# Kernel optimization log

Measured on AMD Instinct MI355X. Metric: run time of the kernel, lower is better.

Reference implementation:

```python
"""Two layers of a parallel-branch hybrid decoder trunk (Griffin-style gated merge).

Per layer (pre-RMSNorm, plain residual adds):
  h = RMSNorm(x)
  one combined input projection of h whose columns are partitioned into
    [MLA q-compression | MLA kv-compression + decoupled rope key |
     SWA-GQA q | SWA-GQA k | SWA-GQA v | memory cross-attn q | 3 branch gates]
  branch A: multi-head latent attention (DeepSeek-V3), causal, decoupled rotary key
  branch B: sliding-window (128) GQA with learned per-head sinks (gpt-oss), banded
            blocks, T5 relative-position bias (table shared by both layers)
  branch C: cross-attention (4 heads) into 256 memory tokens
  y = sum_b sigmoid(gate_b(h)) * (o_b @ W_o_b);  x += y @ W_out
  x += SquaredReLU-MLP(RMSNorm(x))
Final RMSNorm.

Inputs: x (BATCH, SEQ, D_MODEL) f32, mem (BATCH, 256, D_MODEL) f32, parameters.
Output: (BATCH, SEQ, D_MODEL).
"""
import math
import jax, jax.numpy as jnp
from jax import lax

D_MODEL = 1024
BATCH = 1
SEQ = 16384
DEPTH = 2

MLA_HEADS = 8
MLA_Q_LORA = 256
MLA_KV_LORA = 128
MLA_NOPE = 64
MLA_ROPE = 32
MLA_V = 64
Q_BLOCK = 128
ROPE_THETA = 10000.0
SWA_HEADS = 8
SWA_KV_HEADS = 2
SWA_HD = 64
WINDOW = 128
BLOCK = 128
REL_BUCKETS = 32
REL_MAX_DIST = 128
MEM_LEN = 256
MEM_HEADS = 4
MEM_HD = 128
N_BRANCH = 3
D_FF = 4 * D_MODEL
EPS = 1e-6

IN_SIZES = (
    MLA_Q_LORA,
    MLA_KV_LORA + MLA_ROPE,
    SWA_HEADS * SWA_HD,
    SWA_KV_HEADS * SWA_HD,
    SWA_KV_HEADS * SWA_HD,
    MEM_HEADS * MEM_HD,
    N_BRANCH * D_MODEL,
)
IN_COLS = sum(IN_SIZES)


def rms_norm(x, g):
    x32 = x.astype(jnp.float32)
    y = x32 * lax.rsqrt(jnp.mean(x32 * x32, axis=-1, keepdims=True) + EPS)
    return y.astype(x.dtype) * g


def split_points():
    pts, acc = [], 0
    for s in IN_SIZES[:-1]:
        acc += s
        pts.append(acc)
    return pts


def rope_tables(seq):
    pos = jnp.arange(seq, dtype=jnp.float32)
    inv = 1.0 / (ROPE_THETA ** (jnp.arange(0, MLA_ROPE, 2, dtype=jnp.float32) / MLA_ROPE))
    ang = pos[:, None] * inv[None, :]
    return jnp.cos(ang), jnp.sin(ang)


def apply_rope(t, cos, sin):
    cos = cos.astype(t.dtype)
    sin = sin.astype(t.dtype)
    t1, t2 = jnp.split(t, 2, axis=-1)
    return jnp.concatenate([t1 * cos - t2 * sin, t2 * cos + t1 * sin], axis=-1)


def t5_bucket(dist):
    """Causal (unidirectional) T5 bucket of non-negative distance q-k."""
    n = jnp.maximum(dist, 0)
    max_exact = REL_BUCKETS // 2
    nf = jnp.maximum(n, 1).astype(jnp.float32)
    large = max_exact + (jnp.log(nf / max_exact) / math.log(REL_MAX_DIST / max_exact)
                         * (REL_BUCKETS - max_exact)).astype(jnp.int32)
    large = jnp.minimum(large, REL_BUCKETS - 1)
    return jnp.where(n < max_exact, n, large)


def mla_attention(q_nope, q_rope, k_nope, k_rope, v):
    """Causal MLA over 128-query blocks.
    q_nope (B,S,H,NOPE), q_rope (B,S,H,ROPE), k_nope (B,S,H,NOPE), k_rope (B,S,ROPE) shared,
    v (B,S,H,V) -> (B,S,H*V)."""
    B, S = q_nope.shape[0], q_nope.shape[1]
    nb = S // Q_BLOCK
    scale = (MLA_NOPE + MLA_ROPE) ** -0.5
    k_pos = jnp.arange(S)

    def to_blocks(t):
        return jnp.moveaxis(t.reshape(B, nb, Q_BLOCK, *t.shape[2:]), 1, 0)

    def one_block(args):
        qn, qr, i = args
        s = (jnp.einsum('bqhd,bkhd->bhqk', qn, k_nope)
             + jnp.einsum('bqhd,bkd->bhqk', qr, k_rope)).astype(jnp.float32) * scale
        q_pos = i * Q_BLOCK + jnp.arange(Q_BLOCK)
        s = jnp.where(k_pos[None, :] <= q_pos[:, None], s, -jnp.inf)
        p = jax.nn.softmax(s, axis=-1).astype(v.dtype)
        return jnp.einsum('bhqk,bkhd->bqhd', p, v)

    out = lax.map(one_block, (to_blocks(q_nope), to_blocks(q_rope), jnp.arange(nb)))
    return jnp.moveaxis(out, 0, 1).reshape(B, S, MLA_HEADS * MLA_V)


def swa_attention(q, k, v, rel_bias, sinks):
    """Sliding-window GQA with T5 bias and per-head sink logits, banded blocks.
    q (B,S,SWA_HEADS,HD), k/v (B,S,SWA_KV_HEADS,HD), rel_bias (BUCKETS,SWA_HEADS),
    sinks (SWA_HEADS,) -> (B,S,SWA_HEADS*HD)."""
    B, S = q.shape[0], q.shape[1]
    nb = S // BLOCK
    G, R = SWA_KV_HEADS, SWA_HEADS // SWA_KV_HEADS
    qb = q.reshape(B, nb, BLOCK, G, R, SWA_HD)
    kb = k.reshape(B, nb, BLOCK, G, SWA_HD)
    vb = v.reshape(B, nb, BLOCK, G, SWA_HD)

    def with_prev(t):
        prev = jnp.pad(t, ((0, 0), (1, 0), (0, 0), (0, 0), (0, 0)))[:, :-1]
        return jnp.concatenate([prev, t], axis=2)

    kk, vv = with_prev(kb), with_prev(vb)
    s = jnp.einsum('bnqgrd,bnkgd->bngrqk', qb, kk).astype(jnp.float32) * (SWA_HD ** -0.5)

    qi = jnp.arange(BLOCK)[:, None]
    kj = jnp.arange(2 * BLOCK)[None, :]
    dist = qi + BLOCK - kj
    bias = rel_bias.astype(jnp.float32)[t5_bucket(dist)]
    bias = jnp.transpose(bias, (2, 0, 1)).reshape(G, R, BLOCK, 2 * BLOCK)
    band = (dist >= 0) & (dist < WINDOW)
    has_prev = (jnp.arange(nb) > 0)[:, None, None] | (kj >= BLOCK)[None]
    valid = band[None] & has_prev
    s = jnp.where(valid[None, :, None, None], s + bias, -jnp.inf)

    sink = jnp.broadcast_to(sinks.astype(jnp.float32).reshape(1, 1, G, R, 1, 1),
                            s.shape[:-1] + (1,))
    p = jax.nn.softmax(jnp.concatenate([s, sink], axis=-1), axis=-1)[..., :-1].astype(v.dtype)
    o = jnp.einsum('bngrqk,bnkgd->bnqgrd', p, vv)
    return o.reshape(B, S, SWA_HEADS * SWA_HD)


def mem_attention(q, km, vm):
    """Cross-attention into memory tokens. q (B,S,Hm,Dm), km/vm (B,M,Hm,Dm) -> (B,S,Hm*Dm)."""
    B, S = q.shape[0], q.shape[1]
    s = jnp.einsum('bshd,bmhd->bhsm', q, km).astype(jnp.float32) * (MEM_HD ** -0.5)
    p = jax.nn.softmax(s, axis=-1).astype(vm.dtype)
    return jnp.einsum('bhsm,bmhd->bshd', p, vm).reshape(B, S, MEM_HEADS * MEM_HD)


def setup_inputs(seed: int = 0) -> dict:
    key = jax.random.key(seed)
    ks = jax.random.split(key, 24)

    def nrm(k, shape, scale):
        return jax.random.normal(k, shape, jnp.float32) * scale

    def gain(k, shape):
        return 1.0 + 0.02 * jax.random.normal(k, shape, jnp.float32)

    L, D = DEPTH, D_MODEL
    return {
        "x": nrm(ks[0], (BATCH, SEQ, D), 1.0),
        "mem": nrm(ks[1], (BATCH, MEM_LEN, D), 1.0),
        "rel_bias": nrm(ks[2], (REL_BUCKETS, SWA_HEADS), 0.5),
        "attn_norm": gain(ks[3], (L, D)),
        "mem_norm": gain(ks[4], (L, D)),
        "w_in": nrm(ks[5], (L, D, IN_COLS), D ** -0.5),
        "b_gate": nrm(ks[6], (L, N_BRANCH * D), 0.02),
        "mla_q_norm": gain(ks[7], (L, MLA_Q_LORA)),
        "w_uq": nrm(ks[8], (L, MLA_Q_LORA, MLA_HEADS * (MLA_NOPE + MLA_ROPE)), MLA_Q_LORA ** -0.5),
        "mla_kv_norm": gain(ks[9], (L, MLA_KV_LORA)),
        "w_ukv": nrm(ks[10], (L, MLA_KV_LORA, MLA_HEADS * (MLA_NOPE + MLA_V)), MLA_KV_LORA ** -0.5),
        "attn_sinks": nrm(ks[11], (L, SWA_HEADS), 0.5),
        "w_mem_kv": nrm(ks[12], (L, D, 2 * MEM_HEADS * MEM_HD), D ** -0.5),
        "w_o_mla": nrm(ks[13], (L, MLA_HEADS * MLA_V, D), (MLA_HEADS * MLA_V) ** -0.5),
        "w_o_swa": nrm(ks[14], (L, SWA_HEADS * SWA_HD, D), (SWA_HEADS * SWA_HD) ** -0.5),
        "w_o_mem": nrm(ks[15], (L, MEM_HEADS * MEM_HD, D), (MEM_HEADS * MEM_HD) ** -0.5),
        "w_out": nrm(ks[16], (L, D, D), D ** -0.5),
        "mlp_norm": gain(ks[17], (L, D)),
        "w_up": nrm(ks[18], (L, D, D_FF), D ** -0.5),
        "w_down": nrm(ks[19], (L, D_FF, D), D_FF ** -0.5),
        "final_norm": gain(ks[20], (D,)),
    }


def reference(x, mem, rel_bias, attn_norm, mem_norm, w_in, b_gate, mla_q_norm, w_uq,
              mla_kv_norm, w_ukv, attn_sinks, w_mem_kv, w_o_mla, w_o_swa, w_o_mem,
              w_out, mlp_norm, w_up, w_down, final_norm):
    B, S, D = x.shape
    cos, sin = rope_tables(S)
    pts = split_points()

    for l in range(DEPTH):
        h = rms_norm(x, attn_norm[l])
        proj = h @ w_in[l]
        c_q, kv_a, q_s, k_s, v_s, q_m, gates = jnp.split(proj, pts, axis=-1)

        c_q = rms_norm(c_q, mla_q_norm[l])
        q = (c_q @ w_uq[l]).reshape(B, S, MLA_HEADS, MLA_NOPE + MLA_ROPE)
        q_nope = q[..., :MLA_NOPE]
        q_pe = apply_rope(q[..., MLA_NOPE:], cos[:, None, :], sin[:, None, :])
        c_kv = rms_norm(kv_a[..., :MLA_KV_LORA], mla_kv_norm[l])
        k_pe = apply_rope(kv_a[..., MLA_KV_LORA:], cos, sin)
        kv = (c_kv @ w_ukv[l]).reshape(B, S, MLA_HEADS, MLA_NOPE + MLA_V)
        o_mla = mla_attention(q_nope, q_pe, kv[..., :MLA_NOPE], k_pe, kv[..., MLA_NOPE:])

        o_swa = swa_attention(q_s.reshape(B, S, SWA_HEADS, SWA_HD),
                              k_s.reshape(B, S, SWA_KV_HEADS, SWA_HD),
                              v_s.reshape(B, S, SWA_KV_HEADS, SWA_HD),
                              rel_bias, attn_sinks[l])

        mn = rms_norm(mem, mem_norm[l])
        kvm = (mn @ w_mem_kv[l]).reshape(mem.shape[0], MEM_LEN, 2, MEM_HEADS, MEM_HD)
        o_mem = mem_attention(q_m.reshape(B, S, MEM_HEADS, MEM_HD), kvm[:, :, 0], kvm[:, :, 1])

        g = jax.nn.sigmoid(gates + b_gate[l]).reshape(B, S, N_BRANCH, D)
        y = (g[..., 0, :] * (o_mla @ w_o_mla[l])
             + g[..., 1, :] * (o_swa @ w_o_swa[l])
             + g[..., 2, :] * (o_mem @ w_o_mem[l]))
        x = x + y @ w_out[l]

        h = rms_norm(x, mlp_norm[l])
        x = x + jnp.square(jax.nn.relu(h @ w_up[l])) @ w_down[l]

    return rms_norm(x, final_norm)
```

## Files before the change

### kernel.hip

```cpp
#include <hip/hip_runtime.h>
#include <hip/hip_cooperative_groups.h>
#include <cstdio>
#include <cstdint>
namespace cg = cooperative_groups;
namespace pg8 {
#define PG8_LAS __attribute__((address_space(3)))
typedef unsigned short bf16_t;
typedef short bf16x8 __attribute__((ext_vector_type(8)));
typedef float f32x4 __attribute__((ext_vector_type(4)));
typedef unsigned u32x4 __attribute__((ext_vector_type(4)));
constexpr int BM = 256, BK = 64, HALF = 128, HTB = HALF * BK * 2  , STAGE_BYTES = 8 * HTB, NXCD = 8, WGM = 8;

__host__ __device__ __forceinline__ int lds_byte(int r, int c) { const int st = (r >> 4) * 2 + (c >> 5), rr = r & 15, cc = c & 31, ob = rr * 64 + cc * 2; return st * 1024 + (ob ^ (((ob >> 9) & 1) << 5)); }
__host__ __device__ __forceinline__ void stage_rc(int b, int& R, int& C) { const int st = b / 1024, sb = b % 1024, swz = sb ^ (((sb >> 9) & 1) << 5); R = (st >> 1) * 16 + swz / 64; C = (st & 1) * 32 + (swz % 64) / 2; }
__host__ __device__ __forceinline__ int perm32(int rho) { const int n = rho >> 4, i = rho & 15; return 8 * (i >> 2) + 4 * n + (i & 3); }

struct Unit { int pm, pn; };
struct Gemm { const bf16_t* A; const bf16_t* Bt; int M, N, K; };

struct StaticOrder {
    int nM, nN, nwg, G, c;
    __host__ __device__ void init(int M, int N, int G_, int c_) { nM = M / BM; nN = N / BM; nwg = nM * nN; G = G_; c = c_; }
    __host__ __device__ bool next(int i, Unit& u) const {
        const long L = (long)i * G + c; if (L >= nwg) return false;
        int wgid = (int)L; { const int q = nwg / NXCD, r = nwg % NXCD, xcd = wgid % NXCD, off = wgid / NXCD; wgid = (xcd < r ? xcd * (q + 1) : r * (q + 1) + (xcd - r) * q) + off; }
        const int nig = WGM * nN, gid = wgid / nig, fm = gid * WGM, gsz = (nM - fm) < WGM ? (nM - fm) : WGM;
        u.pm = fm + ((wgid % nig) % gsz); u.pn = (wgid % nig) / gsz; return true;
    }
    __device__ __forceinline__ void a_ready(const Unit&) const {}
    __device__ __forceinline__ void done(const Unit&) const {}
};

__device__ __forceinline__ unsigned cvt_pk_bf16(float lo, float hi) { unsigned r; asm volatile("v_cvt_pk_bf16_f32 %0, %1, %2" : "=v"(r) : "v"(lo), "v"(hi)); return r; }
typedef float f32x2 __attribute__((ext_vector_type(2)));
template <class Epi, class Sched, bool ALIGN_EPI = false, bool SP2 = false>
__device__ __forceinline__ void gemm_phase(PG8_LAS unsigned char* lds, const Gemm g, const Sched& S, const Epi& E) {
    const int tid = threadIdx.x, wid = __builtin_amdgcn_readfirstlane(tid >> 6), lane = tid & 63, wr = wid >> 2, wc = wid & 3, fr = lane & 15, fq = lane >> 4;
    const int K = g.K, nt = K / BK;
    unsigned voffA[2], voffB[2];
#pragma unroll
    for (int i = 0; i < 2; ++i) { int R, C; stage_rc(tid * 16 + i * 8192, R, C); const int Rb = Epi::PERM ? ((R & ~31) + perm32(R & 31)) : R;
        voffA[i] = (unsigned)(R * K + C) * 2u; voffB[i] = (unsigned)(Rb * K + C) * 2u; }
    const size_t kstep = (size_t)(BK * 2);
    const size_t hstep = (size_t)HALF * K * 2;
    const size_t tstep = 2 * hstep;
    const unsigned ldsw = (unsigned)wid * 1024u;
    const int aoff = lds_byte(wr * 64 + fr, fq * 8), boff = lds_byte(wc * 32 + fr, fq * 8);
#define PG8_SA(b, h) (((b) * 2 + (h)) * HTB)
#define PG8_SB(b, h) ((4 + (b) * 2 + (h)) * HTB)
#define PG8_STAGE(bufoff, gbase, voff) do { _Pragma("unroll") for (int _i = 0; _i < 2; ++_i) \
        __builtin_amdgcn_global_load_lds((const unsigned*)((const char*)(gbase) + (voff)[_i]), (PG8_LAS unsigned*)(lds + (bufoff) + ldsw + _i * 8192), 16, 0, 0); } while (0)
#define PG8_LDA(dst, b, h) do { _Pragma("unroll") for (int m = 0; m < 4; ++m) _Pragma("unroll") for (int k = 0; k < 2; ++k) dst[m][k] = *(const PG8_LAS bf16x8*)(lds + PG8_SA(b, h) + aoff + m * 2048 + k * 1024); } while (0)
#define PG8_LDB(dst, b, h) do { _Pragma("unroll") for (int n = 0; n < 2; ++n) _Pragma("unroll") for (int k = 0; k < 2; ++k) dst[n][k] = *(const PG8_LAS bf16x8*)(lds + PG8_SB(b, h) + boff + n * 2048 + k * 1024); } while (0)
#define PG8_MMA(ai, bj, At, Bt) do { __builtin_amdgcn_s_setprio(1); _Pragma("unroll") for (int m = 0; m < 4; ++m) _Pragma("unroll") for (int n = 0; n < 2; ++n) _Pragma("unroll") for (int k = 0; k < 2; ++k) \
        acc[ai][bj][m][n] = __builtin_amdgcn_mfma_f32_16x16x32_bf16(Bt[n][k], At[m][k], acc[ai][bj][m][n], 0, 0, 0); __builtin_amdgcn_s_setprio(0); } while (0)
#define PG8_WAIT_V(n) asm volatile("s_waitcnt vmcnt(" #n ")" ::: "memory")
#define PG8_WAIT_L(n) asm volatile("s_waitcnt lgkmcnt(" #n ")" ::: "memory")
#define PG8_BAR __builtin_amdgcn_s_barrier()
#define PG8_SCHED __builtin_amdgcn_sched_barrier(0)
    Unit cur, nxt; int ui = 0;
    if (!S.next(0, cur)) return;
    f32x4 acc[2][2][4][2];
#pragma unroll
    for (int a = 0; a < 2; ++a)
#pragma unroll
        for (int b = 0; b < 2; ++b)
#pragma unroll
            for (int m = 0; m < 4; ++m)
#pragma unroll
                for (int n = 0; n < 2; ++n) acc[a][b][m][n] = (f32x4){0.f, 0.f, 0.f, 0.f};
    bf16x8 At[4][2], B0[2][2], B1[2][2];
    const char* cA = (const char*)g.A + (size_t)cur.pm * tstep; const char* cB = (const char*)g.Bt + (size_t)cur.pn * tstep;
    S.a_ready(cur);
    if constexpr (SP2) {
        PG8_STAGE(PG8_SB(0, 0), cB, voffB); PG8_STAGE(PG8_SB(0, 1), cB + hstep, voffB); PG8_STAGE(PG8_SA(0, 0), cA, voffA); PG8_STAGE(PG8_SA(0, 1), cA + hstep, voffA);
        if (wr == 1) PG8_BAR;
        PG8_WAIT_V(2); PG8_BAR;
        PG8_STAGE(PG8_SB(1, 0), cB + kstep, voffB); PG8_STAGE(PG8_SA(1, 0), cA + kstep, voffA); PG8_STAGE(PG8_SB(1, 1), cB + hstep + kstep, voffB);
        PG8_WAIT_V(6); PG8_BAR;
    } else {
        PG8_STAGE(PG8_SB(0, 0), cB, voffB); PG8_STAGE(PG8_SA(0, 0), cA, voffA); PG8_STAGE(PG8_SB(0, 1), cB + hstep, voffB); PG8_STAGE(PG8_SA(0, 1), cA + hstep, voffA);
        if (wr == 1) PG8_BAR;
        PG8_WAIT_V(4); PG8_BAR;
        PG8_STAGE(PG8_SB(1, 0), cB + kstep, voffB); PG8_STAGE(PG8_SA(1, 0), cA + kstep, voffA); PG8_STAGE(PG8_SB(1, 1), cB + hstep + kstep, voffB);
        PG8_WAIT_V(6); PG8_BAR;
    }
    for (;;) {
        const bool has_next = S.next(ui + 1, nxt);
        const char* nA = has_next ? (const char*)g.A + (size_t)nxt.pm * tstep : cA; const char* nB = has_next ? (const char*)g.Bt + (size_t)nxt.pn * tstep : cB;
        for (int t = 0; t < nt; t += 2) {
            const bool last = (t == nt - 2);
            const char* a1 = cA + (size_t)(t + 1) * kstep;
            const char* a2 = last ? nA : cA + (size_t)(t + 2) * kstep; const char* b2 = last ? nB : cB + (size_t)(t + 2) * kstep;
            const char* a3 = a2 + kstep; const char* b3 = b2 + kstep;
            if (last && has_next) S.a_ready(nxt);
            if constexpr (SP2) {
            PG8_LDB(B0, 0, 0); PG8_LDB(B1, 0, 1); PG8_SCHED; PG8_LDA(At, 0, 0); PG8_STAGE(PG8_SA(1, 1), a1 + hstep, voffA);
            PG8_WAIT_V(8); PG8_WAIT_L(0); PG8_BAR; PG8_MMA(0, 0, At, B0); PG8_MMA(0, 1, At, B1); PG8_BAR; PG8_SCHED;
            PG8_LDA(At, 0, 1); PG8_STAGE(PG8_SB(0, 0), b2, voffB); PG8_STAGE(PG8_SB(0, 1), b2 + hstep, voffB); PG8_STAGE(PG8_SA(0, 0), a2, voffA);
            PG8_WAIT_V(8); PG8_WAIT_L(0); PG8_BAR; PG8_MMA(1, 0, At, B0); PG8_MMA(1, 1, At, B1); PG8_BAR; PG8_SCHED;
            PG8_LDB(B0, 1, 0); PG8_LDB(B1, 1, 1); PG8_SCHED; PG8_LDA(At, 1, 0); PG8_STAGE(PG8_SA(0, 1), a2 + hstep, voffA);
            PG8_WAIT_V(8); PG8_WAIT_L(0); PG8_BAR; PG8_MMA(0, 0, At, B0); PG8_MMA(0, 1, At, B1); PG8_BAR; PG8_SCHED;
            PG8_LDA(At, 1, 1); PG8_STAGE(PG8_SB(1, 0), b3, voffB); PG8_STAGE(PG8_SB(1, 1), b3 + hstep, voffB); PG8_STAGE(PG8_SA(1, 0), a3, voffA);
            PG8_WAIT_V(8); PG8_WAIT_L(0); PG8_BAR; PG8_MMA(1, 0, At, B0); PG8_MMA(1, 1, At, B1); PG8_BAR; PG8_SCHED;
            } else {
            PG8_LDB(B0, 0, 0); PG8_SCHED; PG8_LDA(At, 0, 0); PG8_STAGE(PG8_SA(1, 1), a1 + hstep, voffA);
            PG8_WAIT_L(8); PG8_BAR; PG8_WAIT_L(0); PG8_MMA(0, 0, At, B0); PG8_BAR; PG8_SCHED;
            PG8_LDB(B1, 0, 1); PG8_STAGE(PG8_SB(0, 0), b2, voffB);
            PG8_BAR; PG8_WAIT_L(0); PG8_MMA(0, 1, At, B1); PG8_BAR;
            PG8_LDA(At, 0, 1); PG8_STAGE(PG8_SA(0, 0), a2, voffA);
            PG8_BAR; PG8_WAIT_L(0); PG8_MMA(1, 0, At, B0); PG8_BAR; PG8_SCHED;
            PG8_STAGE(PG8_SB(0, 1), b2 + hstep, voffB);
            PG8_WAIT_V(6); PG8_BAR; PG8_MMA(1, 1, At, B1); PG8_BAR;
            PG8_LDB(B0, 1, 0); PG8_SCHED; PG8_LDA(At, 1, 0); PG8_STAGE(PG8_SA(0, 1), a2 + hstep, voffA);
            PG8_WAIT_L(8); PG8_BAR; PG8_WAIT_L(0); PG8_MMA(0, 0, At, B0); PG8_BAR; PG8_SCHED;
            PG8_LDB(B1, 1, 1); PG8_STAGE(PG8_SB(1, 0), b3, voffB);
            PG8_BAR; PG8_WAIT_L(0); PG8_MMA(0, 1, At, B1); PG8_BAR;
            PG8_LDA(At, 1, 1); PG8_STAGE(PG8_SA(1, 0), a3, voffA);
            PG8_BAR; PG8_WAIT_L(0); PG8_MMA(1, 0, At, B0); PG8_BAR; PG8_SCHED;
            PG8_STAGE(PG8_SB(1, 1), b3 + hstep, voffB);
// ... 273 lines not shown
    ATT_LOAD(t_begin);
    ATT_STORE(0);
    __syncthreads();
    for (int t = t_begin; t < t_end; ++t) {
        const int buf = (t - t_begin) & 1;
        const bool more = (t + 1 < t_end);
        if (more) ATT_LOAD(t + 1);
        bool skip = false;
        if (MODE == 0) skip = (64 * t > R0 + 31);
        if (MODE == 1) skip = (64 * t > R0 + 31) || (64 * t + 63 < R0 - 127);
        if (!skip) {
            f32x16 p0, p1;
#pragma unroll
            for (int i = 0; i < 16; ++i) { p0[i] = 0.f; p1[i] = 0.f; }
            const LAS unsigned char* kp = lds + OFF_K + buf * KBUF + r * KSTR + h * 16;
#pragma unroll
            for (int c = 0; c < NC; ++c) {
                const bf16x8 k0 = *(const LAS bf16x8*)(kp + c * 32);
                const bf16x8 k1 = *(const LAS bf16x8*)(kp + 32 * KSTR + c * 32);
                p0 = MFMA32(k0, qr[c], p0); p1 = MFMA32(k1, qr[c], p1);
            }
            const int qa = R0 + r;
            if (MODE == 0) {
                if (64 * t + 63 > R0) {
#pragma unroll
                    for (int i = 0; i < 16; ++i) { const int kv = 64 * t + crow(i, h); if (kv > qa) p0[i] = -INFINITY; if (kv + 32 > qa) p1[i] = -INFINITY; }
                }
            }
            if (MODE == 1) {
#pragma unroll
                for (int i = 0; i < 16; ++i) { const int d0 = qa - (64 * t + crow(i, h)), d1 = d0 - 32;
                    const float b0 = biasl[d0 & 127], b1 = biasl[d1 & 127];
                    p0[i] = (d0 >= 0 && d0 < 128) ? p0[i] + b0 : -INFINITY; p1[i] = (d1 >= 0 && d1 < 128) ? p1[i] + b1 : -INFINITY; }
            }
            float mx = fmaxf(p0[0], p1[0]);
#pragma unroll
            for (int i = 1; i < 16; ++i) mx = fmaxf(mx, fmaxf(p0[i], p1[i]));
            mx = fmaxf(mx, __shfl_xor(mx, 32));
            const float mnew = fmaxf(mrun, mx);
            const float alpha = __builtin_amdgcn_exp2f(mrun - mnew);
            mrun = mnew;
            float ls = 0.f;
#pragma unroll
            for (int i = 0; i < 16; ++i) { p0[i] = __builtin_amdgcn_exp2f(p0[i] - mnew); p1[i] = __builtin_amdgcn_exp2f(p1[i] - mnew); ls += p0[i] + p1[i]; }
            lrun = lrun * alpha + ls;
#pragma unroll
            for (int db = 0; db < NDB; ++db)
#pragma unroll
                for (int i = 0; i < 16; ++i) o[db][i] *= alpha;
            bf16x8 pa[4];
#pragma unroll
            for (int s = 0; s < 4; ++s) {
                u32x4 pk;
                if (s < 2) { pk.x = cvtpk(p0[8 * s + 0], p0[8 * s + 1]); pk.y = cvtpk(p0[8 * s + 2], p0[8 * s + 3]); pk.z = cvtpk(p0[8 * s + 4], p0[8 * s + 5]); pk.w = cvtpk(p0[8 * s + 6], p0[8 * s + 7]); }
                else { const int s2 = s - 2; pk.x = cvtpk(p1[8 * s2 + 0], p1[8 * s2 + 1]); pk.y = cvtpk(p1[8 * s2 + 2], p1[8 * s2 + 3]); pk.z = cvtpk(p1[8 * s2 + 4], p1[8 * s2 + 5]); pk.w = cvtpk(p1[8 * s2 + 6], p1[8 * s2 + 7]); }
                pa[s] = __builtin_bit_cast(bf16x8, pk);
            }
            const LAS unsigned char* vp = lds + OFF_V + buf * VBUF + r * VSTR + h * 16;
#pragma unroll
            for (int db = 0; db < NDB; ++db)
#pragma unroll
                for (int s = 0; s < 4; ++s) {
                    const bf16x8 vf = *(const LAS bf16x8*)(vp + db * 32 * VSTR + s * 32);
                    o[db] = MFMA32(vf, pa[s], o[db]);
                }
        }
        if (more) ATT_STORE(buf ^ 1);
        __syncthreads();
    }
    lrun += __shfl_xor(lrun, 32);
    const float inv = 1.f / lrun;
    bf16_t* orow = O + (size_t)(R0 + r) * opitch;
#pragma unroll
    for (int db = 0; db < NDB; ++db)
#pragma unroll
        for (int g = 0; g < 4; ++g) {
            u32x2 wv; wv.x = cvtpk(o[db][4 * g + 0] * inv, o[db][4 * g + 1] * inv); wv.y = cvtpk(o[db][4 * g + 2] * inv, o[db][4 * g + 3] * inv);
            *(u32x2*)(orow + 32 * db + 8 * g + 4 * h) = wv;
        }
#undef ATT_LOAD
#undef ATT_STORE
}

__device__ __forceinline__ int map_col(int kind, int off, int n) {
    switch (kind) {
    case 1: {
        if (n < 256) return n;
        if (n < 512) { const int j = n - 256; if (j < 128) return 256 + j; if (j < 160) { const int p = j - 128; return 384 + 16 * ((p >> 2) & 1) + 4 * (p >> 3) + (p & 3); } return -1; }
        if (n < 1024) return 416 + (n - 512);
        if (n < 1280) return 928 + (n - 1024);
        return 1184 + (n - 1280);
    }
    case 2: {
        if (n < 512) return (n >> 6) * 96 + (n & 63);
        const int j = n - 512, hd = j >> 5, p = j & 31; return hd * 96 + 64 + 16 * ((p >> 2) & 1) + 4 * (p >> 3) + (p & 3);
    }
    case 3: {
        if (n < 512) return (n >> 6) * 128 + (n & 63);
        const int j = n - 512; return (j >> 6) * 128 + 64 + (j & 63);
    }
    default: return off + n;
    }
}
__device__ __forceinline__ void conv_matrix(const float* W, int K, int Nsrc, const float* gain, bf16_t* WT, int Ndst, int kind, int off, LAS float* scr, int gw, int ngw, int lane) {
    const int nblk = Ndst / 64, nitems = (K / 64) * nblk;
    const int kq = lane >> 4, n4 = lane & 15;
    for (int it = gw; it < nitems; it += ngw) {
        const int kb = it / nblk, nb = it % nblk, k0 = 64 * kb, n0 = 64 * nb;
        const int src = map_col(kind, off, n0 + 4 * n4);
        f32x4 v[16];
#pragma unroll
        for (int i = 0; i < 16; ++i) { v[i] = (f32x4){0.f, 0.f, 0.f, 0.f}; if (src >= 0) v[i] = *(const f32x4*)(W + (size_t)(k0 + 4 * i + kq) * Nsrc + src); }
        if (gain) {
#pragma unroll
            for (int i = 0; i < 16; ++i) v[i] = v[i] * gain[k0 + 4 * i + kq];
        }
#pragma unroll
        for (int i = 0; i < 16; ++i) { LAS float* d = scr + (4 * i + kq) * 65 + 4 * n4; d[0] = v[i][0]; d[1] = v[i][1]; d[2] = v[i][2]; d[3] = v[i][3]; }
        asm volatile("s_waitcnt lgkmcnt(0)" ::: "memory");
        const int c = lane & 7;
#pragma unroll
        for (int j = 0; j < 8; ++j) { const int n = (lane >> 3) + 8 * j; const LAS float* sp = scr + (8 * c) * 65 + n;
            u32x4 o; o.x = cvtpk(sp[0 * 65], sp[1 * 65]); o.y = cvtpk(sp[2 * 65], sp[3 * 65]); o.z = cvtpk(sp[4 * 65], sp[5 * 65]); o.w = cvtpk(sp[6 * 65], sp[7 * 65]);
            *(u32x4*)(WT + (size_t)(n0 + n) * K + k0 + 8 * c) = o; }
        asm volatile("s_waitcnt lgkmcnt(0)" ::: "memory");
    }
}
__device__ __forceinline__ float row_to_bf16(const float* xrow, bf16_t* orow, int lane) {
    const f32x4* xr = (const f32x4*)xrow + lane;
    f32x4 v[4]; float s = 0.f;
#pragma unroll
    for (int j = 0; j < 4; ++j) { v[j] = xr[64 * j]; s += (v[j][0] * v[j][0] + v[j][1] * v[j][1]) + (v[j][2] * v[j][2] + v[j][3] * v[j][3]); }
    u32x2* o8 = (u32x2*)orow + lane;
#pragma unroll
    for (int j = 0; j < 4; ++j) { u32x2 wv; wv.x = cvtpk(v[j][0], v[j][1]); wv.y = cvtpk(v[j][2], v[j][3]); o8[64 * j] = wv; }
    return wave_sum(s);
}
__device__ __forceinline__ float rope_inv(int i) {
    const float t[16] = {1.000000000e+00f, 5.623413324e-01f, 3.162277639e-01f, 1.778279394e-01f, 1.000000015e-01f, 5.623412877e-02f, 3.162277862e-02f, 1.778279431e-02f,
                         9.999999776e-03f, 5.623413250e-03f, 3.162277862e-03f, 1.778279431e-03f, 1.000000047e-03f, 5.623413017e-04f, 3.162277862e-04f, 1.778279402e-04f};
    float r = t[0];
#pragma unroll
    for (int k = 1; k < 16; ++k) r = (i == k) ? t[k] : r;
    return r;
}

#define XB_TMO      128
#define XB_XCNT(j)  (256  + 64 * (j))
#define XB_XSUB(j)  (1280 + 64 * (j))
#define XB_XGEN(j)  (2304 + 64 * (j))
#define XB_TOP      3328
#define XB_TOPGEN   3392
#define XCD_BAR_WORDS 3456
#define XB_SPIN_CAP (1u << 18)

__device__ __forceinline__ unsigned xb_ld(unsigned* p)              { return __hip_atomic_load(p, __ATOMIC_RELAXED, __HIP_MEMORY_SCOPE_AGENT); }
__device__ __forceinline__ unsigned xb_add(unsigned* p, unsigned v) { return __hip_atomic_fetch_add(p, v, __ATOMIC_RELAXED, __HIP_MEMORY_SCOPE_AGENT); }
__device__ __forceinline__ unsigned xb_xcc_id() { return (unsigned)__builtin_amdgcn_s_getreg((3 << 11) | 20) & 0xFu; }
#define XB_SPIN(cond, bar) do { unsigned _sp = 0; while (cond) { __builtin_amdgcn_s_sleep(1); \
    if ((++_sp & 255u) == 0u) { if (xb_ld(&(bar)[XB_TMO])) break; if (_sp > XB_SPIN_CAP) { atomicAdd(&(bar)[XB_TMO], 1u); break; } } } } while (0)

struct XcdBarrier {
    unsigned* bar; unsigned x;
    volatile LAS unsigned* st;
};

__device__ __forceinline__ XcdBarrier xcd_barrier_post(unsigned* bar, volatile LAS unsigned* st) {
    XcdBarrier b; b.bar = bar; b.x = xb_xcc_id(); b.st = st;
    if (threadIdx.x == 0) (void)xb_add(&bar[XB_XCNT(b.x)], 1u);
    return b;
}
__device__ __forceinline__ void xcd_barrier_complete(unsigned* bar, unsigned x, unsigned& nloc, unsigned& nx) {
    const unsigned G = gridDim.x * gridDim.y * gridDim.z;
    unsigned sum, cnt, mine, sp = 0u;
    for (;;) {
        sum = 0u; cnt = 0u; mine = 0u;
#pragma unroll
        for (unsigned j = 0; j < 16; ++j) { const unsigned c = xb_ld(&bar[XB_XCNT(j)]); sum += c; cnt += (c > 0u) ? 1u : 0u; mine = (j == x) ? c : mine; }
        if (sum == G) break;
        __builtin_amdgcn_s_sleep(1);
        if ((++sp & 255u) == 0u) { if (xb_ld(&bar[XB_TMO])) break; if (sp > XB_SPIN_CAP) { atomicAdd(&bar[XB_TMO], 1u); break; } }
    }
    nloc = mine > 0u ? mine : 1u; nx = cnt > 0u ? cnt : 1u;
}

__device__ __forceinline__ void xcd_barrier(const XcdBarrier& b) {
    asm volatile("s_waitcnt vmcnt(0)" ::: "memory");
    __syncthreads();
    if (threadIdx.x == 0) {
        unsigned* bar = b.bar;
        __builtin_amdgcn_s_waitcnt(0);
        unsigned nloc = b.st[0], nx = b.st[1];
        if (nloc == 0u) { xcd_barrier_complete(bar, b.x, nloc, nx); b.st[0] = nloc; b.st[1] = nx; }
        const unsigned old = xb_add(&bar[XB_XSUB(b.x)], 1u);
        const unsigned gen = old / nloc;
        if (old + 1u == (gen + 1u) * nloc) {
            __builtin_amdgcn_fence(__ATOMIC_RELEASE, "agent");
            asm volatile("s_waitcnt vmcnt(0)" ::: "memory");
            const unsigned og = xb_add(&bar[XB_TOP], 1u);
            const unsigned tg = og / nx;
            if (og + 1u == (tg + 1u) * nx) xb_add(&bar[XB_TOPGEN], 1u);
            else XB_SPIN(xb_ld(&bar[XB_TOPGEN]) == tg, bar);
            __builtin_amdgcn_fence(__ATOMIC_ACQUIRE, "agent");
            xb_add(&bar[XB_XGEN(b.x)], 1u);
            asm volatile("s_waitcnt vmcnt(0)" ::: "memory");
        } else {
            XB_SPIN(xb_ld(&bar[XB_XGEN(b.x)]) == gen, bar);
            __builtin_amdgcn_fence(__ATOMIC_ACQUIRE, "agent");
            asm volatile("s_waitcnt vmcnt(0)" ::: "memory");
        }
    }
    __syncthreads();
}

constexpr int LDS_BYTES = 147456;
__global__ void __launch_bounds__(512, 2) fwd_mega(Args a) {
    extern __shared__ __attribute__((aligned(16))) unsigned char lds_raw[];
    LAS unsigned char* lds = (LAS unsigned char*)lds_raw;
    cg::grid_group grid = cg::this_grid();
    const int tid = threadIdx.x, lane = tid & 63, wave = __builtin_amdgcn_readfirstlane(tid >> 6);
    const int G = gridDim.x, bid = blockIdx.x;
    unsigned char* ws = a.ws;

    {
        bf16_t* XB = (bf16_t*)(ws + WS_XB);
        float* RS = (float*)(ws + WS_RS);
        LAS float* scr = (LAS float*)(lds + wave * 16896);
        const int gw = bid * 8 + wave, ngw = G * 8;
        for (int l = 0; l < NL; ++l) {
            bf16_t* WL = (bf16_t*)(ws + WS_W + (size_t)l * W_LAYER_BYTES);
            const float* an = a.in[I_ATTN_NORM] + l * D;
            conv_matrix(a.in[I_W_IN] + (size_t)l * D * INCOLS, D, INCOLS, an, WL + W_IN, 1792, 1, 0, scr, gw, ngw, lane);
            conv_matrix(a.in[I_W_IN] + (size_t)l * D * INCOLS, D, INCOLS, an, WL + W_G, 3072, 0, 1696, scr, gw, ngw, lane);
            conv_matrix(a.in[I_W_UQ] + (size_t)l * 256 * 768, 256, 768, a.in[I_QNORM] + l * 256, WL + W_UQ, 768, 2, 0, scr, gw, ngw, lane);
            conv_matrix(a.in[I_W_UKV] + (size_t)l * 128 * 1024, 128, 1024, a.in[I_KVNORM] + l * 128, WL + W_UKV, 1024, 3, 0, scr, gw, ngw, lane);
            conv_matrix(a.in[I_W_MEMKV] + (size_t)l * D * 1024, D, 1024, a.in[I_MEM_NORM] + l * D, WL + W_MEM, 1024, 0, 0, scr, gw, ngw, lane);
            conv_matrix(a.in[I_WO_MLA] + (size_t)l * 512 * D, 512, D, nullptr, WL + W_O, 1024, 0, 0, scr, gw, ngw, lane);
            conv_matrix(a.in[I_WO_SWA] + (size_t)l * 512 * D, 512, D, nullptr, WL + W_O + (size_t)1024 * 512, 1024, 0, 0, scr, gw, ngw, lane);
            conv_matrix(a.in[I_WO_MEM] + (size_t)l * 512 * D, 512, D, nullptr, WL + W_O + (size_t)2 * 1024 * 512, 1024, 0, 0, scr, gw, ngw, lane);
            conv_matrix(a.in[I_W_OUT] + (size_t)l * D * D, D, D, nullptr, WL + W_OUT, 1024, 0, 0, scr, gw, ngw, lane);
            conv_matrix(a.in[I_W_UP] + (size_t)l * D * DFF, D, DFF, a.in[I_MLP_NORM] + l * D, WL + W_UP, 4096, 0, 0, scr, gw, ngw, lane);
            conv_matrix(a.in[I_W_DOWN] + (size_t)l * DFF * D, DFF, D, nullptr, WL + W_DOWN, 1024, 0, 0, scr, gw, ngw, lane);
        }
        for (int m = gw; m < S; m += ngw) { const float ss = row_to_bf16(a.in[I_X] + (size_t)m * D, XB + (size_t)m * D, lane); if (lane == 0) RS[m] = ss; }
        { bf16_t* MEMB = (bf16_t*)(ws + WS_MEMB); float* RSTDM = (float*)(ws + WS_RSTDM);
          for (int m = gw; m < MEML; m += ngw) { const float ss = row_to_bf16(a.in[I_MEM] + (size_t)m * D, MEMB + (size_t)m * D, lane); if (lane == 0) RSTDM[m] = 1.0f / sqrtf(ss * (1.0f / D) + EPS); } }
        const int gt = bid * 512 + tid, ngt = G * 512;
        for (int i = gt; i < 8 * S; i += ngt) RS[S + i] = 0.f;
        { f32x2* ROPE = (f32x2*)(ws + WS_ROPE);
          for (int i = gt; i < S * 16; i += ngt) {
            const int pos = i >> 4, fi = i & 15;
            const float ang = (float)pos * rope_inv(fi);
            const double rev = (double)ang * 0.15915494309189535;
            const float fr = (float)(rev - __builtin_rint(rev));
            f32x2 cs; cs.x = __builtin_amdgcn_cosf(fr); cs.y = __builtin_amdgcn_sinf(fr);
            ROPE[i] = cs;
          } }
        { float* BIAS = (float*)(ws + WS_BIAS);
          for (int i = gt; i < 8 * 128; i += ngt) {
            const int hh = i >> 7, n = i & 127;
            int bucket = n;
            if (n >= 16) { const float lg = __builtin_amdgcn_logf((float)n * 0.0625f) * (16.0f / 3.0f); bucket = 16 + (int)lg; if (bucket > 31) bucket = 31; }
            BIAS[i] = a.in[I_RELB][bucket * 8 + hh] * LOG2E;
          } }
        { float* BG = (float*)(ws + WS_BG); float* SK = (float*)(ws + WS_SINK); float* FN = (float*)(ws + WS_FN);
          for (int i = gt; i < 2 * 3072; i += ngt) BG[i] = a.in[I_B_GATE][i];
          for (int i = gt; i < 16; i += ngt) SK[i] = a.in[I_SINKS][i] * LOG2E;
          for (int i = gt; i < 1024; i += ngt) FN[i] = a.in[I_FNORM][i];
          for (int i = gt; i < 4096; i += ngt) ((unsigned*)(ws + WS_BAR))[i] = 0u;
          if (gt == 0) { unsigned long long* pt = (unsigned long long*)(ws + WS_PTAB); pt[0] = (unsigned long long)(uintptr_t)a.in[I_X]; pt[1] = (unsigned long long)(uintptr_t)a.out; } }
    }
    if (tid < 2) ((volatile LAS unsigned*)(lds + 143360))[tid] = 0u;
    grid.sync();
    const XcdBarrier xbar = xcd_barrier_post((unsigned*)(ws + WS_BAR), (volatile LAS unsigned*)(lds + 143360));

    constexpr int NSTEPS = 14 * NL;
    for (int step = 0; step < NSTEPS; ++step) {
        bool do_sync = true;
        const int l = step / 14, k = step % 14;
        if (k == 4) {
            int tidv = threadIdx.x; asm volatile("" : "+v"(tidv));
            bf16_t* QMLA = (bf16_t*)(ws + WS_QMLA); bf16_t* KMLA = (bf16_t*)(ws + WS_KMLA); bf16_t* VMLA = (bf16_t*)(ws + WS_VMLA); bf16_t* OMLA = (bf16_t*)(ws + WS_OMLA);
            for (int u = bid; u < 256; u += G) {
                const int hh = u & 7, j = u >> 3;
                for (int kk = 0; kk < 2; ++kk) {
                    const int qb = kk == 0 ? 63 - j : j;
                    attn_unit<96, 64, 0>(lds, QMLA + hh * 96, 768, KMLA + hh * 96, 768, VMLA + hh * 64, 512, OMLA + hh * 64, 512, 256 * qb, 0, 4 * (qb + 1), nullptr, 0.f, tidv);
                }
            }
            bf16_t* QS = (bf16_t*)(ws + WS_QS); bf16_t* KS = (bf16_t*)(ws + WS_KS); bf16_t* VS = (bf16_t*)(ws + WS_VS);
            const float* BIAS = (const float*)(ws + WS_BIAS); const float* SK = (const float*)(ws + WS_SINK);
            for (int u = bid; u < 512; u += G) {
                const int hh = u >> 6, qb = u & 63, g = hh >> 2;
                const int tb = 4 * qb - 2 < 0 ? 0 : 4 * qb - 2;
                attn_unit<64, 64, 1>(lds, QS + hh * 64, 512, KS + g * 64, 128, VS + g * 64, 128, QS + hh * 64, 512, 256 * qb, tb, 4 * qb + 4, BIAS + hh * 128, SK[l * 8 + hh], tidv);
            }
            bf16_t* QM = (bf16_t*)(ws + WS_QM); bf16_t* KMEM = (bf16_t*)(ws + WS_KMEM); bf16_t* VMEM = (bf16_t*)(ws + WS_VMEM);
            for (int u = bid; u < 256; u += G) {
                const int hh = u >> 6, qb = u & 63;
                attn_unit<128, 128, 2>(lds, QM + hh * 128, 512, KMEM + hh * 128, 512, VMEM + hh * 128, 512, QM + hh * 128, 512, 256 * qb, 0, 4, nullptr, 0.f, tidv);
            }
        } else {
            const bf16_t* WL = (const bf16_t*)(ws + WS_W + (size_t)l * W_LAYER_BYTES);
            const bf16_t* XB = (const bf16_t*)(ws + WS_XB);
            pg8::Gemm g{}; Epi E{}; int cid = bid;
            E.ws = ws; E.layer = l;
            switch (k) {
            case 0: g = pg8::Gemm{XB, WL + W_IN, S, 1792, 1024}; E.mode = M_WIN; do_sync = false; break;
            case 1: g = pg8::Gemm{(const bf16_t*)(ws + WS_MEMB), WL + W_MEM, MEML, 1024, 1024}; E.mode = M_MEM; cid = G - 1 - bid; break;
            case 2: g = pg8::Gemm{(const bf16_t*)(ws + WS_CQ), WL + W_UQ, S, 768, 256}; E.mode = M_UQ; do_sync = false; break;
            case 3: g = pg8::Gemm{(const bf16_t*)(ws + WS_CKV), WL + W_UKV, S, 1024, 128}; E.mode = M_UKV; cid = G - 1 - bid; break;
            case 5: case 7: case 9: { const int br = (k - 5) >> 1; g = pg8::Gemm{XB, WL + W_G + (size_t)br * 1024 * 1024, S, 1024, 1024}; E.mode = M_GATE; E.br = br; do_sync = false; } break;
            case 6: case 8: case 10: { const int br = (k - 6) >> 1; const bf16_t* Ab = (const bf16_t*)(ws + (br == 0 ? WS_OMLA : (br == 1 ? WS_QS : WS_QM)));
                    g = pg8::Gemm{Ab, WL + W_O + (size_t)br * 1024 * 512, S, 1024, 512}; E.mode = M_Z; E.br = br; do_sync = (k == 10); } break;
            case 11: g = pg8::Gemm{(const bf16_t*)(ws + WS_YB), WL + W_OUT, S, 1024, 1024}; E.mode = M_RES; E.br = 0; break;
            case 12: g = pg8::Gemm{XB, WL + W_UP, S, 4096, 1024}; E.mode = M_UP; break;
            default: g = pg8::Gemm{(const bf16_t*)(ws + WS_H), WL + W_DOWN, S, 1024, 4096}; E.mode = M_RES; E.br = 1; break;
            }
            pg8::StaticOrder SO; SO.init(g.M, g.N, G, cid);
            pg8::gemm_phase<Epi, pg8::StaticOrder, true, true>(lds, g, SO, E);
        }
        if (do_sync) xcd_barrier(xbar);
    }
    {
        const int gw = bid * 8 + wave, ngw = G * 8;
        float* X = *(float* const*)(ws + WS_PTAB + 8);
        const float* rsf = (const float*)(ws + WS_RS) + (size_t)(4 * NL) * S;
        const f32x4* gn = (const f32x4*)(ws + WS_FN) + lane;
        for (int m = gw; m < S; m += ngw) {
            f32x4* xr = (f32x4*)(X + (size_t)m * D) + lane;
            const float rstd = 1.0f / sqrtf(rsf[m] * (1.0f / D) + EPS);
#pragma unroll
            for (int j = 0; j < 4; ++j) { f32x4 v = xr[64 * j]; v = v * rstd * gn[64 * j]; xr[64 * j] = v; }
        }
    }
}

extern "C" void kernel_launch(void* const* d_in, const int* in_sizes, int n_in, void* d_out, int out_size, void* d_ws, size_t ws_size, hipStream_t stream) {
    static int grid = 0;
    if (grid == 0) {
        int dev = 0, cus = 0, per_cu = 0;
        (void)hipGetDevice(&dev);
        (void)hipDeviceGetAttribute(&cus, hipDeviceAttributeMultiprocessorCount, dev);
        (void)hipFuncSetAttribute((const void*)fwd_mega, hipFuncAttributeMaxDynamicSharedMemorySize, LDS_BYTES);
        (void)hipOccupancyMaxActiveBlocksPerMultiprocessor(&per_cu, (const void*)fwd_mega, 512, LDS_BYTES);
        if (per_cu < 1) per_cu = 1;
        grid = cus * per_cu;
        if (grid <= 0) grid = 256;
    }
    Args a{};
    for (int i = 0; i < 21; ++i) a.in[i] = (const float*)d_in[i];
    a.out = (float*)d_out; a.ws = (unsigned char*)d_ws;
    void* args[] = {&a};
    hipError_t e = hipLaunchCooperativeKernel((void*)fwd_mega, dim3(grid), dim3(512), args, LDS_BYTES, stream);
    if (e != hipSuccess) fprintf(stderr, "cooperative launch failed: %s (grid %d)\n", hipGetErrorString(e), grid);
}
```

Baseline: 2.607 ms.

## Add software-pipelined MLA attention unit overlapping next-tile QK with current softmax/PV

Introduces attn_unit_pipe, a causal attention routine that computes QK scores for the next KV tile while running softmax and PV for the current tile. It uses double-buffered K/V in LDS and sched_barriers to interleave MFMA and exp work, plus a lazy max-rescale threshold that skips output rescaling unless the row max grows by more than 8. The MLA branch now calls this routine, and several asm register-pinning tricks limit live ranges of tid/ws. It adds register pressure and complexity, and the thresholded rescale trades exact max tracking for fewer rescales.

```diff
diff --git a/kernel.hip b/kernel.hip
--- a/kernel.hip
+++ b/kernel.hip
@@ -35,7 +35,8 @@
 typedef float f32x2 __attribute__((ext_vector_type(2)));
 template <class Epi, class Sched, bool ALIGN_EPI = false, bool SP2 = false>
 __device__ __forceinline__ void gemm_phase(PG8_LAS unsigned char* lds, const Gemm g, const Sched& S, const Epi& E) {
-    const int tid = threadIdx.x, wid = __builtin_amdgcn_readfirstlane(tid >> 6), lane = tid & 63, wr = wid >> 2, wc = wid & 3, fr = lane & 15, fq = lane >> 4;
+    int tid_o = threadIdx.x; asm volatile("" : "+v"(tid_o));
+    const int tid = tid_o, wid = __builtin_amdgcn_readfirstlane(tid >> 6), lane = tid & 63, wr = wid >> 2, wc = wid & 3, fr = lane & 15, fq = lane >> 4;
     const int K = g.K, nt = K / BK;
     unsigned voffA[2], voffB[2];
 #pragma unroll
@@ -475,6 +476,197 @@
 #undef ATT_STORE
 }
 
+constexpr float ATT_THR = 8.0f;
+__device__ __forceinline__ float max3f(float a, float b, float c) { return __builtin_fmaxf(__builtin_fmaxf(a, b), c); }
+template <int DQK>
+__device__ __forceinline__ void att_qk(f32x16& s0, f32x16& s1, const LAS unsigned char* kp, const bf16x8 (&qr)[DQK / 16], const f32x16& negm) {
+    constexpr int NC = DQK / 16, KSTR = (DQK + 8) * 2;
+#pragma unroll
+    for (int c = 0; c < NC; ++c) {
+        const bf16x8 k0 = *(const LAS bf16x8*)(kp + c * 32);
+        const bf16x8 k1 = *(const LAS bf16x8*)(kp + 32 * KSTR + c * 32);
+        if (c == 0) { s0 = MFMA32(k0, qr[0], negm); s1 = MFMA32(k1, qr[0], negm); }
+        else { s0 = MFMA32(k0, qr[c], s0); s1 = MFMA32(k1, qr[c], s1); }
+    }
+}
+template <int MODE>
+__device__ __forceinline__ void att_pre(f32x16& s0, f32x16& s1, f32x16 (&o)[2], f32x16& negm, float& mhat, float& lrun, bool& first, int t, int R0, int qa, int h, const LAS float* biasl) {
+    if (MODE == 0) {
+        if (64 * t + 63 > R0) {
+#pragma unroll
+            for (int i = 0; i < 16; ++i) { const int kv = 64 * t + crow(i, h); if (kv > qa) s0[i] = -INFINITY; if (kv + 32 > qa) s1[i] = -INFINITY; }
+        }
+    }
+    if (MODE == 1) {
+#pragma unroll
+        for (int i = 0; i < 16; ++i) { const int d0 = qa - (64 * t + crow(i, h)), d1 = d0 - 32;
+            const float b0 = biasl[d0 & 127], b1 = biasl[d1 & 127];
+            s0[i] = (d0 >= 0 && d0 < 128) ? s0[i] + b0 : -INFINITY; s1[i] = (d1 >= 0 && d1 < 128) ? s1[i] + b1 : -INFINITY; }
+    }
+    float a = max3f(s0[0], s0[1], s1[0]), b = max3f(s0[2], s0[3], s1[1]); a = max3f(a, s1[2], s1[3]);
+#pragma unroll
+    for (int i = 4; i < 16; i += 4) { a = max3f(a, s0[i], s0[i + 1]); b = max3f(b, s0[i + 2], s0[i + 3]); a = max3f(a, s1[i], s1[i + 1]); b = max3f(b, s1[i + 2], s1[i + 3]); }
+    float rm = __builtin_fmaxf(a, b);
+    { auto rr = __builtin_amdgcn_permlane32_swap(__float_as_uint(rm), __float_as_uint(rm), false, false); rm = __builtin_fmaxf(__uint_as_float(rr[0]), __uint_as_float(rr[1])); }
+    if (first || __any(rm > ATT_THR)) {
+        const float dl = first ? rm : __builtin_fmaxf(rm, 0.f);
+        mhat += dl;
+#pragma unroll
+        for (int i = 0; i < 16; ++i) { s0[i] -= dl; s1[i] -= dl; }
+#pragma unroll
+        for (int i = 0; i < 16; ++i) negm[i] = -mhat;
+        if (!first) { const float f = __builtin_amdgcn_exp2f(-dl); lrun *= f;
+#pragma unroll
+            for (int i = 0; i < 16; ++i) { o[0][i] *= f; o[1][i] *= f; } }
+        first = false;
+    }
+}
+__device__ __forceinline__ void att_post(f32x16& s0, f32x16& s1, float& lrun, bf16x8 (&pa)[4]) {
+    float ls = 0.f;
+#pragma unroll
+    for (int i = 0; i < 16; ++i) { s0[i] = __builtin_amdgcn_exp2f(s0[i]); s1[i] = __builtin_amdgcn_exp2f(s1[i]); ls += s0[i] + s1[i]; }
+    lrun += ls;
+#pragma unroll
+    for (int s = 0; s < 2; ++s) {
+        u32x4 pk; pk.x = cvtpk(s0[8 * s + 0], s0[8 * s + 1]); pk.y = cvtpk(s0[8 * s + 2], s0[8 * s + 3]); pk.z = cvtpk(s0[8 * s + 4], s0[8 * s + 5]); pk.w = cvtpk(s0[8 * s + 6], s0[8 * s + 7]);
+        pa[s] = __builtin_bit_cast(bf16x8, pk);
+        u32x4 pq; pq.x = cvtpk(s1[8 * s + 0], s1[8 * s + 1]); pq.y = cvtpk(s1[8 * s + 2], s1[8 * s + 3]); pq.z = cvtpk(s1[8 * s + 4], s1[8 * s + 5]); pq.w = cvtpk(s1[8 * s + 6], s1[8 * s + 7]);
+        pa[2 + s] = __builtin_bit_cast(bf16x8, pq);
+    }
+}
+__device__ __forceinline__ void att_pv(f32x16 (&o)[2], const bf16x8 (&pa)[4], const LAS unsigned char* vp) {
+#pragma unroll
+    for (int db = 0; db < 2; ++db)
+#pragma unroll
+        for (int s = 0; s < 4; ++s) {
+            const bf16x8 vf = *(const LAS bf16x8*)(vp + db * 32 * 144 + s * 32);
+            o[db] = MFMA32(vf, pa[s], o[db]);
+        }
+}
+template <int DQK, int C_LO, int C_HI>
+__device__ __forceinline__ void att_qk_part(f32x16& s0, f32x16& s1, const LAS unsigned char* kp, const bf16x8 (&qr)[DQK / 16], const f32x16& negm) {
+    constexpr int KSTR = (DQK + 8) * 2;
+#pragma unroll
+    for (int c = C_LO; c < C_HI; ++c) {
+        const bf16x8 k0 = *(const LAS bf16x8*)(kp + c * 32);
+        const bf16x8 k1 = *(const LAS bf16x8*)(kp + 32 * KSTR + c * 32);
+        if (c == 0) { s0 = MFMA32(k0, qr[0], negm); s1 = MFMA32(k1, qr[0], negm); }
+        else { s0 = MFMA32(k0, qr[c], s0); s1 = MFMA32(k1, qr[c], s1); }
+    }
+}
+__device__ __forceinline__ void att_post_half(f32x16& s, float& lrun, bf16x8& pa0, bf16x8& pa1) {
+    float ls = 0.f;
+#pragma unroll
+    for (int i = 0; i < 16; ++i) { s[i] = __builtin_amdgcn_exp2f(s[i]); ls += s[i]; }
+    lrun += ls;
+    u32x4 pk; pk.x = cvtpk(s[0], s[1]); pk.y = cvtpk(s[2], s[3]); pk.z = cvtpk(s[4], s[5]); pk.w = cvtpk(s[6], s[7]);
+    pa0 = __builtin_bit_cast(bf16x8, pk);
+    u32x4 pq; pq.x = cvtpk(s[8], s[9]); pq.y = cvtpk(s[10], s[11]); pq.z = cvtpk(s[12], s[13]); pq.w = cvtpk(s[14], s[15]);
+    pa1 = __builtin_bit_cast(bf16x8, pq);
+}
+template <int S_LO>
+__device__ __forceinline__ void att_pv_half(f32x16 (&o)[2], const bf16x8& pa0, const bf16x8& pa1, const LAS unsigned char* vp) {
+#pragma unroll
+    for (int db = 0; db < 2; ++db) {
+        const bf16x8 v0 = *(const LAS bf16x8*)(vp + db * 32 * 144 + S_LO * 32);
+        const bf16x8 v1 = *(const LAS bf16x8*)(vp + db * 32 * 144 + (S_LO + 1) * 32);
+        o[db] = MFMA32(v0, pa0, o[db]); o[db] = MFMA32(v1, pa1, o[db]);
+    }
+}
+template <int DQK, int MODE>
+__device__ __forceinline__ void attn_unit_pipe(LAS unsigned char* lds, const bf16_t* Q, int qpitch, const bf16_t* K, int kpitch, const bf16_t* V, int vpitch,
+                                               bf16_t* O, int opitch, int q0, int t_begin, int t_end, const float* biasrow, float sink_l2, int tid_in) {
+    int tid = tid_in; asm volatile("" : "+v"(tid));
+    constexpr int DV = 64, KSTR = (DQK + 8) * 2, VSTR = 144, KBUF = 64 * KSTR, VBUF = DV * VSTR;
+    constexpr int NKC = DQK / 8, NKCH = 64 * NKC, KIT = (NKCH + 511) / 512, NC = DQK / 16;
+    constexpr int OFF_K = 0, OFF_V = 2 * KBUF, OFF_BIAS = 2 * KBUF + 2 * VBUF;
+    const int lane = tid & 63, w = __builtin_amdgcn_readfirstlane(tid >> 6), r = lane & 31, h = lane >> 5;
+    const int R0 = q0 + 32 * w, qa = R0 + r;
+    LAS float* biasl = (LAS float*)(lds + OFF_BIAS);
+    if (MODE == 1) { if (tid < 128) biasl[tid] = biasrow[tid]; }
+    bf16x8 qr[NC];
+#pragma unroll
+    for (int c = 0; c < NC; ++c) qr[c] = *(const bf16x8*)(Q + (size_t)(R0 + r) * qpitch + 16 * c + 8 * h);
+    u32x4 kst[KIT], vst;
+    const int vpos = (lane & ~15) | (((lane >> 2) & 1) << 3) | (((lane >> 3) & 1) << 2) | (lane & 3);
+#define ATP_LOADK(t) do { \
+        _Pragma("unroll") for (int i_ = 0; i_ < KIT; ++i_) { const int c_ = tid + 512 * i_; if (c_ < NKCH) { const int row_ = c_ / NKC, col_ = c_ % NKC; \
+            kst[i_] = *(const u32x4*)(K + (size_t)(64 * (t) + row_) * kpitch + col_ * 8); } } } while (0)
+#define ATP_LOADV(t) do { vst = *(const u32x4*)(V + (size_t)(64 * (t) + lane) * vpitch + w * 8); } while (0)
+#define ATP_STOREK(buf) do { \
+        _Pragma("unroll") for (int i_ = 0; i_ < KIT; ++i_) { const int c_ = tid + 512 * i_; if (c_ < NKCH) { const int row_ = c_ / NKC, col_ = c_ % NKC; \
+            *(LAS u32x4*)(lds + OFF_K + (buf) * KBUF + row_ * KSTR + col_ * 16) = kst[i_]; } } } while (0)
+#define ATP_STOREV(buf) do { LAS unsigned short* vd_ = (LAS unsigned short*)(lds + OFF_V + (buf) * VBUF + (w * 8) * VSTR + vpos * 2); \
+            vd_[0 * (VSTR / 2)] = (unsigned short)(vst.x & 0xffffu); vd_[1 * (VSTR / 2)] = (unsigned short)(vst.x >> 16); \
+            vd_[2 * (VSTR / 2)] = (unsigned short)(vst.y & 0xffffu); vd_[3 * (VSTR / 2)] = (unsigned short)(vst.y >> 16); \
+            vd_[4 * (VSTR / 2)] = (unsigned short)(vst.z & 0xffffu); vd_[5 * (VSTR / 2)] = (unsigned short)(vst.z >> 16); \
+            vd_[6 * (VSTR / 2)] = (unsigned short)(vst.w & 0xffffu); vd_[7 * (VSTR / 2)] = (unsigned short)(vst.w >> 16); } while (0)
+#define ATP_SKIP(t) ((MODE == 0) ? (64 * (t) > R0 + 31) : ((MODE == 1) ? ((64 * (t) > R0 + 31) || (64 * (t) + 63 < R0 - 127)) : false))
+
+    float mhat = (MODE == 1) ? sink_l2 : 0.f;
+    float lrun = (MODE == 1 && h == 0) ? 1.f : 0.f;
+    bool first = (MODE != 1);
+    f32x16 o[2], negm, sA0, sA1, sB0, sB1; bf16x8 pa[4];
+#pragma unroll
+    for (int i = 0; i < 16; ++i) { o[0][i] = 0.f; o[1][i] = 0.f; negm[i] = -mhat; sA0[i] = 0.f; sA1[i] = 0.f; sB0[i] = 0.f; sB1[i] = 0.f; }
+    const LAS unsigned char* kbase = lds + OFF_K + r * KSTR + h * 16;
+    const LAS unsigned char* vbase = lds + OFF_V + r * VSTR + h * 16;
+
+    ATP_LOADK(t_begin); ATP_LOADV(t_begin); ATP_STOREK(0); ATP_STOREV(0);
+    if (t_begin + 1 < t_end) { ATP_LOADK(t_begin + 1); ATP_STOREK(1); }
+    __syncthreads();
+    if (!ATP_SKIP(t_begin)) att_qk<DQK>(sA0, sA1, kbase, qr, negm);
+    __syncthreads();
+#define ATP_ITER_FAST(C0, C1, N0, N1, T) do { \
+        const int t_ = (T); const int sc_ = (t_ - t_begin) & 1; \
+        ATP_LOADK(t_ + 2); ATP_LOADV(t_ + 1); \
+        const LAS unsigned char* kpn_ = kbase + (sc_ ^ 1) * KBUF; const LAS unsigned char* vpc_ = vbase + sc_ * VBUF; \
+        att_pre<2>(C0, C1, o, negm, mhat, lrun, first, t_, R0, qa, h, biasl); \
+        __builtin_amdgcn_sched_barrier(0); \
+        att_qk_part<DQK, 0, NC>(N0, N1, kpn_, qr, negm); att_post_half(C0, lrun, pa[0], pa[1]); \
+        __builtin_amdgcn_sched_barrier(0); \
+        att_pv_half<0>(o, pa[0], pa[1], vpc_); att_post_half(C1, lrun, pa[2], pa[3]); \
+        __builtin_amdgcn_sched_barrier(0); \
+        att_pv_half<2>(o, pa[2], pa[3], vpc_); \
+        ATP_STOREK(sc_); ATP_STOREV(sc_ ^ 1); \
+        __syncthreads(); } while (0)
+#define ATP_ITER_GEN(C0, C1, N0, N1, T) do { \
+        const int t_ = (T); const bool m1_ = (t_ + 1 < t_end), m2_ = (t_ + 2 < t_end); \
+        if (m2_) ATP_LOADK(t_ + 2); if (m1_) ATP_LOADV(t_ + 1); \
+        const bool sk_ = ATP_SKIP(t_), skn_ = !m1_ || ATP_SKIP(t_ + 1); \
+        const int sc_ = (t_ - t_begin) & 1; \
+        const LAS unsigned char* kpn_ = kbase + (sc_ ^ 1) * KBUF; const LAS unsigned char* vpc_ = vbase + sc_ * VBUF; \
+        if (!sk_) att_pre<MODE>(C0, C1, o, negm, mhat, lrun, first, t_, R0, qa, h, biasl); \
+        if (!skn_) att_qk<DQK>(N0, N1, kpn_, qr, negm); \
+        if (!sk_) { att_post(C0, C1, lrun, pa); att_pv(o, pa, vpc_); } \
+        if (m2_) ATP_STOREK(sc_); if (m1_) ATP_STOREV(sc_ ^ 1); \
+        __syncthreads(); } while (0)
+    int t = t_begin;
+    if (MODE == 0) {
+        const int n_fast = (q0 >> 6) - 1;
+        for (; t + 1 < n_fast; t += 2) { ATP_ITER_FAST(sA0, sA1, sB0, sB1, t); ATP_ITER_FAST(sB0, sB1, sA0, sA1, t + 1); }
+    }
+    for (; t < t_end; ++t) { ATP_ITER_GEN(sA0, sA1, sB0, sB1, t); sA0 = sB0; sA1 = sB1; }
+
+    { auto rr = __builtin_amdgcn_permlane32_swap(__float_as_uint(lrun), __float_as_uint(lrun), false, false); lrun = __uint_as_float(rr[0]) + __uint_as_float(rr[1]); }
+    const float inv = 1.f / lrun;
+    bf16_t* orow = O + (size_t)(R0 + r) * opitch;
+#pragma unroll
+    for (int db = 0; db < 2; ++db)
+#pragma unroll
+        for (int g = 0; g < 4; ++g) {
+            u32x2 wv; wv.x = cvtpk(o[db][4 * g + 0] * inv, o[db][4 * g + 1] * inv); wv.y = cvtpk(o[db][4 * g + 2] * inv, o[db][4 * g + 3] * inv);
+            *(u32x2*)(orow + 32 * db + 8 * g + 4 * h) = wv;
+        }
+#undef ATP_LOADK
+#undef ATP_LOADV
+#undef ATP_STOREK
+#undef ATP_STOREV
+#undef ATP_SKIP
+#undef ATP_ITER_FAST
+#undef ATP_ITER_GEN
+}
+
 __device__ __forceinline__ int map_col(int kind, int off, int n) {
     switch (kind) {
     case 1: {
@@ -613,9 +805,10 @@
     cg::grid_group grid = cg::this_grid();
     const int tid = threadIdx.x, lane = tid & 63, wave = __builtin_amdgcn_readfirstlane(tid >> 6);
     const int G = gridDim.x, bid = blockIdx.x;
-    unsigned char* ws = a.ws;
+    unsigned char* ws_k = a.ws;
 
     {
+        unsigned char* ws = ws_k;
         bf16_t* XB = (bf16_t*)(ws + WS_XB);
         float* RS = (float*)(ws + WS_RS);
         LAS float* scr = (LAS float*)(lds + wave * 16896);
@@ -665,12 +858,13 @@
     }
     if (tid < 2) ((volatile LAS unsigned*)(lds + 143360))[tid] = 0u;
     grid.sync();
-    const XcdBarrier xbar = xcd_barrier_post((unsigned*)(ws + WS_BAR), (volatile LAS unsigned*)(lds + 143360));
+    const XcdBarrier xbar = xcd_barrier_post((unsigned*)(ws_k + WS_BAR), (volatile LAS unsigned*)(lds + 143360));
 
     constexpr int NSTEPS = 14 * NL;
     for (int step = 0; step < NSTEPS; ++step) {
         bool do_sync = true;
         const int l = step / 14, k = step % 14;
+        unsigned char* ws = ws_k; asm volatile("" : "+s"(ws));
         if (k == 4) {
             int tidv = threadIdx.x; asm volatile("" : "+v"(tidv));
             bf16_t* QMLA = (bf16_t*)(ws + WS_QMLA); bf16_t* KMLA = (bf16_t*)(ws + WS_KMLA); bf16_t* VMLA = (bf16_t*)(ws + WS_VMLA); bf16_t* OMLA = (bf16_t*)(ws + WS_OMLA);
@@ -678,9 +872,10 @@
                 const int hh = u & 7, j = u >> 3;
                 for (int kk = 0; kk < 2; ++kk) {
                     const int qb = kk == 0 ? 63 - j : j;
-                    attn_unit<96, 64, 0>(lds, QMLA + hh * 96, 768, KMLA + hh * 96, 768, VMLA + hh * 64, 512, OMLA + hh * 64, 512, 256 * qb, 0, 4 * (qb + 1), nullptr, 0.f, tidv);
+                    attn_unit_pipe<96, 0>(lds, QMLA + hh * 96, 768, KMLA + hh * 96, 768, VMLA + hh * 64, 512, OMLA + hh * 64, 512, 256 * qb, 0, 4 * (qb + 1), nullptr, 0.f, tidv);
                 }
             }
+            tidv = threadIdx.x; asm volatile("" : "+v"(tidv));
             bf16_t* QS = (bf16_t*)(ws + WS_QS); bf16_t* KS = (bf16_t*)(ws + WS_KS); bf16_t* VS = (bf16_t*)(ws + WS_VS);
             const float* BIAS = (const float*)(ws + WS_BIAS); const float* SK = (const float*)(ws + WS_SINK);
             for (int u = bid; u < 512; u += G) {
@@ -688,6 +883,7 @@
                 const int tb = 4 * qb - 2 < 0 ? 0 : 4 * qb - 2;
                 attn_unit<64, 64, 1>(lds, QS + hh * 64, 512, KS + g * 64, 128, VS + g * 64, 128, QS + hh * 64, 512, 256 * qb, tb, 4 * qb + 4, BIAS + hh * 128, SK[l * 8 + hh], tidv);
             }
+            tidv = threadIdx.x; asm volatile("" : "+v"(tidv));
             bf16_t* QM = (bf16_t*)(ws + WS_QM); bf16_t* KMEM = (bf16_t*)(ws + WS_KMEM); bf16_t* VMEM = (bf16_t*)(ws + WS_VMEM);
             for (int u = bid; u < 256; u += G) {
                 const int hh = u >> 6, qb = u & 63;
@@ -716,6 +912,9 @@
         if (do_sync) xcd_barrier(xbar);
     }
     {
+        unsigned char* ws = ws_k;
+        int tidf = threadIdx.x; asm volatile("" : "+v"(tidf));
+        const int lane = tidf & 63, wave = __builtin_amdgcn_readfirstlane(tidf >> 6);
         const int gw = bid * 8 + wave, ngw = G * 8;
         float* X = *(float* const*)(ws + WS_PTAB + 8);
         const float* rsf = (const float*)(ws + WS_RS) + (size_t)(4 * NL) * S;
```

After: 2.425 ms. 7.0% less time.
